# Kernel tuning notes

Measured on AMD Instinct MI355X. Metric: run time of the kernel, lower is better.

Reference implementation:

```python
import jax, jax.numpy as jnp
from jax import lax
import numpy as np

D_MODEL = 2048
BATCH = 4
SEQ = 8192
DEPTH = 4

GRID_W = 64
CTX_LEN = 256
HEAD_DIM = 128
ROPE_THETA = 10000.0

RET_HEADS = 4
RET_DIM = RET_HEADS * HEAD_DIM
RET_CHUNK = 128
SWA_HEADS = 6
SWA_KV_HEADS = 2
SWA_GROUP = SWA_HEADS // SWA_KV_HEADS
SWA_WINDOW = 128
SWA_BLOCK = 128
MLA_HEADS = 6
MLA_Q_RANK = 512
MLA_KV_RANK = 256
MLA_NOPE_DIM = 128
MLA_ROPE_DIM = 64
MLA_V_DIM = 128
MLA_Q_BLOCK = 128
MLA_SCALE = (MLA_NOPE_DIM + MLA_ROPE_DIM) ** -0.5

MIX_WIDTH = RET_DIM + SWA_HEADS * HEAD_DIM + MLA_HEADS * MLA_V_DIM
IN_SPLITS = (RET_DIM, RET_DIM, RET_DIM, RET_DIM,
             SWA_HEADS * HEAD_DIM, SWA_KV_HEADS * HEAD_DIM, SWA_KV_HEADS * HEAD_DIM,
             MLA_Q_RANK, MLA_KV_RANK, MLA_ROPE_DIM)
IN_WIDTH = 4 * RET_DIM + (SWA_HEADS + 2 * SWA_KV_HEADS) * HEAD_DIM + MLA_Q_RANK + MLA_KV_RANK + MLA_ROPE_DIM

D_FF = 5632
CONV_W = 3
N_MOD = 6
LN_EPS = 1e-5
RMS_EPS = 1e-6
NEG_INF = -1e30
DEEPNORM_ALPHA = (2 * DEPTH) ** 0.25
DEEPNORM_BETA = (8 * DEPTH) ** -0.25


def layer_norm(x, g, b):
    xf = x.astype(jnp.float32)
    mu = jnp.mean(xf, -1, keepdims=True)
    var = jnp.mean(jnp.square(xf - mu), -1, keepdims=True)
    return ((xf - mu) * lax.rsqrt(var + LN_EPS)).astype(x.dtype) * g + b


def rms_norm(x, g=None):
    xf = x.astype(jnp.float32)
    y = (xf * lax.rsqrt(jnp.mean(jnp.square(xf), -1, keepdims=True) + RMS_EPS)).astype(x.dtype)
    return y if g is None else y * g


def heads(t, n):
    return t.reshape(t.shape[:-1] + (n, t.shape[-1] // n))


def axial_rope_tables(n_tokens, dim):
    rows = n_tokens // GRID_W
    r, cc = jnp.meshgrid(jnp.arange(rows, dtype=jnp.float32), jnp.arange(GRID_W, dtype=jnp.float32), indexing="ij")
    r = r.reshape(-1)
    cc = cc.reshape(-1)
    n_freq = dim // 4
    inv = ROPE_THETA ** (-jnp.arange(n_freq, dtype=jnp.float32) / n_freq)
    ang_r = r[:, None] * inv
    ang_c = cc[:, None] * inv
    ang = jnp.concatenate([ang_r, ang_r, ang_c, ang_c], axis=-1)
    return jnp.cos(ang), jnp.sin(ang)


def apply_rope(x, cos, sin):
    nq = x.shape[-1] // 4
    xr = x.reshape(x.shape[:-1] + (2, 2, nq))
    rot = jnp.stack([-xr[..., 1, :], xr[..., 0, :]], axis=-2).reshape(x.shape)
    return x * cos[:, None, :].astype(x.dtype) + rot * sin[:, None, :].astype(x.dtype)


def retention_scan(q, k, v, log_gamma, state0):
    B, L, H, dk = q.shape
    dv = v.shape[-1]
    C = RET_CHUNK
    N = L // C
    dt = q.dtype
    qc = q.reshape(B, N, C, H, dk)
    kc = k.reshape(B, N, C, H, dk)
    vc = v.reshape(B, N, C, H, dv)
    pos = jnp.arange(C, dtype=jnp.float32)
    diff = pos[:, None] - pos[None, :]
    intra = jnp.where(diff >= 0, jnp.exp(log_gamma[:, None, None] * jnp.maximum(diff, 0.0)), 0.0).astype(dt)
    q_decay = jnp.exp(log_gamma[:, None] * (pos + 1.0)).astype(dt)
    k_decay = jnp.exp(log_gamma[:, None] * (C - 1.0 - pos)).astype(dt)
    chunk_decay = jnp.exp(log_gamma * C).astype(dt)[None, :, None, None]
    scores = jnp.einsum("bnihd,bnjhd->bnhij", qc, kc) * intra
    inner = jnp.einsum("bnhij,bnjhe->bnihe", scores, vc)
    kv = jnp.einsum("bnjhd,bnjhe,hj->nbhde", kc, vc, k_decay)

    def step(s, kv_n):
        return chunk_decay * s + kv_n, s

    s_final, s_in = lax.scan(step, state0, kv)
    cross = jnp.einsum("bnihd,nbhde,hi->bnihe", qc, s_in, q_decay)
    return (inner + cross).reshape(B, L, H, dv), s_final


def retention_bidir(q, k, v, lg_f, lg_b, s0_f, s0_b):
    out_f, s_f = retention_scan(q, k, v, lg_f, s0_f)
    out_b, s_b = retention_scan(q[:, ::-1], k[:, ::-1], v[:, ::-1], lg_b, s0_b)
    return out_f + out_b[:, ::-1], s_f, s_b


def softmax_with_sink(s, sink_kg):
    col = jnp.broadcast_to(sink_kg[:, :, None, None], s.shape[:-1] + (1,))
    p = jax.nn.softmax(jnp.concatenate([s, col], axis=-1), axis=-1)
    return p[..., :-1]


def swa_latent(q, k, v, k_ctx, v_ctx, sink_kg):
    B, L, H, d = q.shape
    Cb = SWA_BLOCK
    N = L // Cb
    qb = q.reshape(B, N, Cb, SWA_KV_HEADS, SWA_GROUP, d)

    def band(t):
        tp = jnp.pad(t, ((0, 0), (Cb, Cb), (0, 0), (0, 0))).reshape(B, N + 2, Cb, SWA_KV_HEADS, d)
        return jnp.concatenate([tp[:, :-2], tp[:, 1:-1], tp[:, 2:]], axis=2)

    kw, vw = band(k), band(v)
    scale = d ** -0.5
    s_loc = jnp.einsum("bnqkgd,bnskd->bnkgqs", qb, kw).astype(jnp.float32) * scale
    n_i = jnp.arange(N)[:, None, None]
    q_i = jnp.arange(Cb)[None, :, None]
    s_j = jnp.arange(3 * Cb)[None, None, :]
    key_pos = n_i * Cb + s_j - Cb
    valid = (jnp.abs(key_pos - (n_i * Cb + q_i)) <= SWA_WINDOW) & (key_pos >= 0) & (key_pos < L)
    s_loc = jnp.where(valid[None, :, None, None], s_loc, NEG_INF)
    s_ctx = jnp.einsum("bnqkgd,btkd->bnkgqt", qb, k_ctx).astype(jnp.float32) * scale
    p = softmax_with_sink(jnp.concatenate([s_loc, s_ctx], axis=-1), sink_kg).astype(v.dtype)
    out = (jnp.einsum("bnkgqs,bnskd->bnqkgd", p[..., :3 * Cb], vw)
           + jnp.einsum("bnkgqt,btkd->bnqkgd", p[..., 3 * Cb:], v_ctx))
    return out.reshape(B, L, H * d)


def swa_context(q, k, v, sink_kg):
    B, T, H, d = q.shape
    qg = q.reshape(B, T, SWA_KV_HEADS, SWA_GROUP, d)
    s = jnp.einsum("btkgd,bskd->bkgts", qg, k).astype(jnp.float32) * d ** -0.5
    p = softmax_with_sink(s, sink_kg).astype(v.dtype)
    return jnp.einsum("bkgts,bskd->btkgd", p, v).reshape(B, T, H * d)


def mla_project(cq, ckv, kr, q_norm, w_uq, kv_norm, w_ukv, cos, sin):
    B, L, _ = cq.shape
    q = (rms_norm(cq, q_norm) @ w_uq).reshape(B, L, MLA_HEADS, MLA_NOPE_DIM + MLA_ROPE_DIM)
    q_nope, q_rope = q[..., :MLA_NOPE_DIM], q[..., MLA_NOPE_DIM:]
    kv = (rms_norm(ckv, kv_norm) @ w_ukv).reshape(B, L, MLA_HEADS, MLA_NOPE_DIM + MLA_V_DIM)
    k_nope, v = kv[..., :MLA_NOPE_DIM], kv[..., MLA_NOPE_DIM:]
    k_rope = kr[:, :, None, :]
    if cos is not None:
        q_rope = apply_rope(q_rope, cos, sin)
        k_rope = apply_rope(k_rope, cos, sin)
    return q_nope, q_rope, k_nope, k_rope[:, :, 0], v


def mla_attend(q_nope, q_rope, k_nope, k_rope, v):
    s = (jnp.einsum("bqhd,bshd->bhqs", q_nope, k_nope)
         + jnp.einsum("bqhr,bsr->bhqs", q_rope, k_rope)).astype(jnp.float32) * MLA_SCALE
    p = jax.nn.softmax(s, axis=-1).astype(v.dtype)
    return jnp.einsum("bhqs,bshd->bqhd", p, v)


def mla_latent(qn, qr, kn, kr, v):
    B, L, H, _ = qn.shape
    N = L // MLA_Q_BLOCK

    def blocks(t):
        return jnp.moveaxis(t.reshape((B, N, MLA_Q_BLOCK) + t.shape[2:]), 1, 0)

    out = lax.map(lambda qs: mla_attend(qs[0], qs[1], kn, kr, v), (blocks(qn), blocks(qr)))
    return jnp.moveaxis(out, 0, 1).reshape(B, L, H * MLA_V_DIM)


def conv_ffn(h, w_up, conv_w, conv_b, w_down):
    L = h.shape[1]
    u, g = jnp.split(h @ w_up, 2, axis=-1)
    pad = CONV_W // 2
    gp = jnp.pad(g, ((0, 0), (pad, pad), (0, 0)))
    g = sum(gp[:, j:j + L] * conv_w[j] for j in range(CONV_W)) + conv_b
    return (jax.nn.silu(g) * u) @ w_down


def setup_inputs(seed: int = 0) -> dict:
    key = jax.random.key(seed)
    ks = jax.random.split(key, 24)
    f32 = jnp.float32

    def nrm(k, shape, scale):
        return jax.random.normal(k, shape, f32) * scale

    gam = 1.0 - 2.0 ** (-5.0 - np.arange(RET_HEADS))
    logit = jnp.asarray(np.log(gam / (1.0 - gam)), f32)
    return {
        "x": nrm(ks[0], (BATCH, SEQ, D_MODEL), 1.0),
        "c": nrm(ks[1], (BATCH, D_MODEL), 1.0),
        "ctx": nrm(ks[2], (BATCH, CTX_LEN, D_MODEL), 1.0),
        "c_ctx": nrm(ks[3], (D_MODEL,), 1.0),
        "ada_w": nrm(ks[4], (DEPTH, D_MODEL, N_MOD * D_MODEL), 0.5 * D_MODEL ** -0.5),
        "ada_b": nrm(ks[5], (DEPTH, N_MOD * D_MODEL), 0.02),
        "w_in": nrm(ks[6], (DEPTH, D_MODEL, IN_WIDTH), D_MODEL ** -0.5),
        "ret_decay_fwd": logit + nrm(ks[7], (DEPTH, RET_HEADS), 0.1),
        "ret_decay_bwd": logit + nrm(ks[8], (DEPTH, RET_HEADS), 0.1),
        "swa_sink": nrm(ks[9], (DEPTH, SWA_HEADS), 0.5),
        "mla_q_norm": 1.0 + nrm(ks[10], (DEPTH, MLA_Q_RANK), 0.02),
        "mla_w_uq": nrm(ks[11], (DEPTH, MLA_Q_RANK, MLA_HEADS * (MLA_NOPE_DIM + MLA_ROPE_DIM)), MLA_Q_RANK ** -0.5),
        "mla_kv_norm": 1.0 + nrm(ks[12], (DEPTH, MLA_KV_RANK), 0.02),
        "mla_w_ukv": nrm(ks[13], (DEPTH, MLA_KV_RANK, MLA_HEADS * (MLA_NOPE_DIM + MLA_V_DIM)), MLA_KV_RANK ** -0.5),
        "w_o": nrm(ks[14], (DEPTH, MIX_WIDTH, D_MODEL), DEEPNORM_BETA * MIX_WIDTH ** -0.5),
        "ln1_g": 1.0 + nrm(ks[15], (DEPTH, D_MODEL), 0.02),
        "ln1_b": nrm(ks[16], (DEPTH, D_MODEL), 0.02),
        "ffn_w_up": nrm(ks[17], (DEPTH, D_MODEL, 2 * D_FF), D_MODEL ** -0.5),
        "ffn_conv_w": nrm(ks[18], (DEPTH, CONV_W, D_FF), CONV_W ** -0.5),
        "ffn_conv_b": nrm(ks[19], (DEPTH, D_FF), 0.02),
        "ffn_w_down": nrm(ks[20], (DEPTH, D_FF, D_MODEL), DEEPNORM_BETA * D_FF ** -0.5),
        "ln2_g": 1.0 + nrm(ks[21], (DEPTH, D_MODEL), 0.02),
        "ln2_b": nrm(ks[22], (DEPTH, D_MODEL), 0.02),
    }


def reference(x, c, ctx, c_ctx, ada_w, ada_b, w_in, ret_decay_fwd, ret_decay_bwd, swa_sink,
              mla_q_norm, mla_w_uq, mla_kv_norm, mla_w_ukv, w_o, ln1_g, ln1_b,
              ffn_w_up, ffn_conv_w, ffn_conv_b, ffn_w_down, ln2_g, ln2_b):
    B, L, _ = x.shape
# ... rest of the reference not shown
```

## Files before the change

### kernel.hip

```cpp
#include <hip/hip_runtime.h>
#include <cstdio>
#include <cstdint>

#define LAS __attribute__((address_space(3)))
typedef unsigned short bf16_t;
typedef short bf16x8 __attribute__((ext_vector_type(8)));
typedef short s16x4 __attribute__((ext_vector_type(4)));
typedef float f32x4 __attribute__((ext_vector_type(4)));
typedef float f32x16 __attribute__((ext_vector_type(16)));
typedef unsigned u32x4 __attribute__((ext_vector_type(4)));
typedef unsigned u32x2 __attribute__((ext_vector_type(2)));

#ifndef MK_ONE_LAUNCH
#define MK_ONE_LAUNCH 1
#endif

constexpr int D = 2048, NB = 4, SEQ = 8192, DEPTH = 4, CTXL = 256;
constexpr int NLAT = NB * SEQ, NCTX = NB * CTXL, NROWS = NLAT + NCTX;
constexpr int INW = 4160, INWP = 4352, DFF = 5632, DFF2 = 11264;
constexpr int QUPW = 1152, QUPWP = 1280, KVUPW = 1536;
constexpr int NMOD = 6, MODW = NMOD * D;
constexpr float LN_EPS = 1e-5f, RMS_EPS = 1e-6f;
constexpr float ALPHA = 1.6817928305074292f;
constexpr float KSCALE = 0.08838834764831845f;
constexpr float LOG2E = 1.4426950408889634f;

constexpr size_t MiB = 1u << 20;
constexpr size_t WS_CTL = 0, CTL_BYTES = 1 * MiB;
constexpr size_t WS_MOD = 1 * MiB;
constexpr size_t WS_ROPE = 2 * MiB;
constexpr size_t WS_SM = 2 * MiB + 65536;
constexpr int SM_DECF = 0, SM_DECB = 16, SM_SINK = 32, SM_LN1G = 64, SM_LN1B = SM_LN1G + DEPTH * D, SM_LN2G = SM_LN1B + DEPTH * D, SM_LN2B = SM_LN2G + DEPTH * D,
              SM_CONVW = SM_LN2B + DEPTH * D, SM_CONVB = SM_CONVW + DEPTH * 3 * DFF, SM_END = SM_CONVB + DEPTH * DFF;
static_assert(WS_SM + (size_t)SM_END * 4 <= 3 * MiB, "small vectors");
constexpr size_t WS_RS = 3 * MiB;
constexpr size_t WS_W = 5 * MiB;
constexpr size_t W_IN = 0, W_UQ = W_IN + (size_t)INWP * D, W_UKV = W_UQ + (size_t)QUPWP * 512, W_O = W_UKV + (size_t)KVUPW * 256,
                 W_UP = W_O + (size_t)D * D, W_DN = W_UP + (size_t)DFF2 * D, W_LAYER = W_DN + (size_t)D * DFF;
constexpr size_t WS_X = WS_W + W_LAYER * 2 * DEPTH;
constexpr size_t WS_H = WS_X + (size_t)NROWS * D * 4;
constexpr size_t WS_Y = WS_H + (size_t)NROWS * D * 2;
constexpr size_t WS_PROJ = WS_Y + (size_t)NROWS * D * 2;
constexpr size_t WS_QUP = WS_PROJ + (size_t)NROWS * INW * 2;
constexpr size_t WS_KVUP = WS_QUP + (size_t)NROWS * QUPW * 2;
constexpr size_t WS_KVS = WS_KVUP + (size_t)NROWS * KVUPW * 2;
constexpr size_t WS_SIN = WS_KVS + (size_t)NB * 4 * 2 * 33 * 16384 * 4;
constexpr size_t WS_END = WS_SIN + (size_t)NB * 4 * 2 * 33 * 16384 * 2;
constexpr int FCH_LAT = 64 * 256, FCH_ROWS = FCH_LAT + NCTX;
constexpr size_t WS_ACT0 = WS_Y;
constexpr size_t WS_ACT1 = WS_ACT0 + (size_t)FCH_ROWS * DFF * 2;
constexpr int NGRP = FCH_ROWS / 64;
constexpr size_t WS_SB = WS_ACT1 + (size_t)FCH_LAT * DFF * 2;
static_assert(WS_SB + (size_t)2 * NGRP * 3 * DFF * 4 <= WS_QUP, "FFN overlay");
constexpr size_t WS_MIX = WS_QUP;
static_assert(WS_MIX >= WS_QUP && WS_MIX + (size_t)NROWS * D * 2 <= WS_END, "FFN overlay");
static_assert(WS_W % 256 == 0 && W_LAYER % 128 == 0 && WS_X % 256 == 0, "align");

constexpr int LDS_BYTES = 131072 + 512;

#define XB_TMO      128
#define XB_XCNT(j)  (256  + 64 * (j))
#define XB_XSUB(j)  (1280 + 64 * (j))
#define XB_XGEN(j)  (2304 + 64 * (j))
#define XB_TOP      3328
#define XB_TOPGEN   3392
#define XCD_BAR_WORDS 3456
#define XB_SPIN_CAP (1u << 20)

__device__ __forceinline__ unsigned xb_ld(unsigned* p)              { return __hip_atomic_load(p, __ATOMIC_RELAXED, __HIP_MEMORY_SCOPE_AGENT); }
__device__ __forceinline__ unsigned xb_add(unsigned* p, unsigned v) { return __hip_atomic_fetch_add(p, v, __ATOMIC_RELAXED, __HIP_MEMORY_SCOPE_AGENT); }
__device__ __forceinline__ unsigned xb_xcc_id() { return (unsigned)__builtin_amdgcn_s_getreg((3 << 11) | 20) & 0xFu; }
#define XB_SPIN(cond, bar) do { unsigned _sp = 0; while (cond) { __builtin_amdgcn_s_sleep(1); \
    if ((++_sp & 255u) == 0u) { if (xb_ld(&(bar)[XB_TMO])) break; if (_sp > XB_SPIN_CAP) { atomicAdd(&(bar)[XB_TMO], 1u); break; } } } } while (0)

struct XcdBarrier { unsigned* bar; unsigned x; volatile LAS unsigned* st; };

__device__ __forceinline__ XcdBarrier xcd_barrier_post(unsigned* bar, volatile LAS unsigned* st) {
    XcdBarrier b; b.bar = bar; b.x = xb_xcc_id(); b.st = st;
    if (threadIdx.x == 0) (void)xb_add(&bar[XB_XCNT(b.x)], 1u);
    return b;
}
__device__ __forceinline__ void xcd_barrier_complete(unsigned* bar, unsigned x, unsigned& nloc, unsigned& nx) {
    const unsigned G = gridDim.x * gridDim.y * gridDim.z;
    unsigned sum, cnt, mine, sp = 0u;
    for (;;) {
        sum = 0u; cnt = 0u; mine = 0u;
#pragma unroll
        for (unsigned j = 0; j < 16; ++j) { const unsigned c = xb_ld(&bar[XB_XCNT(j)]); sum += c; cnt += (c > 0u) ? 1u : 0u; mine = (j == x) ? c : mine; }
        if (sum == G) break;
        __builtin_amdgcn_s_sleep(1);
        if ((++sp & 255u) == 0u) { if (xb_ld(&bar[XB_TMO])) break; if (sp > XB_SPIN_CAP) { atomicAdd(&bar[XB_TMO], 1u); break; } }
// ... 142 lines not shown
            PG8_BAR; PG8_WAIT_L(0); PG8_MMA(1, 0, At, B0); PG8_BAR; PG8_SCHED;
            PG8_STAGE(PG8_SB(1, 1), b3 + hstepB, voffB);
            PG8_WAIT_V(6); PG8_BAR; PG8_MMA(1, 1, At, B1); PG8_BAR;
        }
        E(acc, cur, wr, wc, fr, fq); S.done(cur);
        if (!has_next) break;
#pragma unroll
        for (int a = 0; a < 2; ++a)
#pragma unroll
            for (int b = 0; b < 2; ++b)
#pragma unroll
                for (int m = 0; m < 4; ++m)
#pragma unroll
                    for (int n = 0; n < 2; ++n) acc[a][b][m][n] = (f32x4){0.f, 0.f, 0.f, 0.f};
        cur = nxt; cA = nA; cB = nB; ++ui;
    }
    PG8_WAIT_V(0);
    if (wr == 0) PG8_BAR;
    PG8_BAR;
#undef PG8_SA
#undef PG8_SB
#undef PG8_STAGE
#undef PG8_LDA
#undef PG8_LDB
#undef PG8_MMA
#undef PG8_WAIT_V
#undef PG8_WAIT_L
#undef PG8_BAR
#undef PG8_SCHED
}


struct EpiProj {
    bf16_t* P; float* RS; const float* thc; const float* ths; const float* tmc; const float* tms;
    __device__ __forceinline__ void operator()(const f32x4 (&acc)[2][2][4][2], const Unit& u, int wr, int wc, int fr, int fq) const {
        asm volatile("" : "+v"(fr), "+v"(fq));
        const int pn = u.pn; const bool lat = u.pm < 128;
        const int row0 = u.pm * BM + wr * 64 + fr;
        if (pn == 16) {
            if (wc < 2) {
#pragma unroll
                for (int ai = 0; ai < 2; ++ai)
#pragma unroll
                    for (int m = 0; m < 4; ++m) {
                        const int row = row0 + ai * HALF + m * 16; const f32x4 v0 = acc[ai][0][m][0], v1 = acc[ai][0][m][1]; f32x4 o0 = v0, o1 = v1;
                        if (lat) { const int pos = row & (SEQ - 1), tp = wc ? (pos & 63) : (pos >> 6);
                            const f32x4 c = *(const f32x4*)(tmc + tp * 16 + 4 * fq), s = *(const f32x4*)(tms + tp * 16 + 4 * fq);
                            o0 = v0 * c - v1 * s; o1 = v1 * c + v0 * s; }
                        bf16_t* rp = P + (size_t)row * INW + 4096 + 32 * wc + 4 * fq;
                        st_bf16x4(rp, o0); st_bf16x4(rp + 16, o1);
                        asm volatile("" ::: "memory");
                    }
            }
            return;
        }
        const bool roped = (pn < 4) || (pn >= 8 && pn < 12);
        if (roped) {
            const float sc = (pn == 2 || pn == 3) ? KSCALE : 1.0f;
            const int colb = pn * BM + 128 * (wc >> 1) + 64 * (wc & 1) + 8 * fq;
#pragma unroll
            for (int ai = 0; ai < 2; ++ai)
#pragma unroll
                for (int m = 0; m < 4; ++m) {
                    const int row = row0 + ai * HALF + m * 16; const int pos = row & (SEQ - 1), tp = (wc & 1) ? (pos & 63) : (pos >> 6);
                    u32x4 w0, w1;
#pragma unroll
                    for (int n = 0; n < 2; ++n) {
                        f32x4 c = (f32x4){1.f, 1.f, 1.f, 1.f}, s = (f32x4){0.f, 0.f, 0.f, 0.f};
                        if (lat) { c = *(const f32x4*)(thc + tp * 32 + 8 * fq + 4 * n); s = *(const f32x4*)(ths + tp * 32 + 8 * fq + 4 * n); }
                        const f32x4 v0 = acc[ai][0][m][n] * sc, v1 = acc[ai][1][m][n] * sc;
                        const f32x4 o0 = v0 * c - v1 * s, o1 = v1 * c + v0 * s;
                        w0[2 * n] = cvtpk(o0[0], o0[1]); w0[2 * n + 1] = cvtpk(o0[2], o0[3]); w1[2 * n] = cvtpk(o1[0], o1[1]); w1[2 * n + 1] = cvtpk(o1[2], o1[3]);
                    }
                    bf16_t* rp = P + (size_t)row * INW + colb;
                    *(u32x4*)rp = w0; *(u32x4*)(rp + 32) = w1;
                    asm volatile("" ::: "memory");
                }
            return;
        }
#pragma unroll
        for (int ai = 0; ai < 2; ++ai)
#pragma unroll
            for (int m = 0; m < 4; ++m) {
                const int row = row0 + ai * HALF + m * 16; bf16_t* rp = P + (size_t)row * INW + pn * BM + wc * 32 + 8 * fq; float ss = 0.f;
#pragma unroll
                for (int bj = 0; bj < 2; ++bj) { const f32x4 v0 = acc[ai][bj][m][0], v1 = acc[ai][bj][m][1];
                    u32x4 w; w[0] = cvtpk(v0[0], v0[1]); w[1] = cvtpk(v0[2], v0[3]); w[2] = cvtpk(v1[0], v1[1]); w[3] = cvtpk(v1[2], v1[3]);
                    *(u32x4*)(rp + bj * HALF) = w;
                    ss += ((v0[0] * v0[0] + v0[1] * v0[1]) + (v0[2] * v0[2] + v0[3] * v0[3])) + ((v1[0] * v1[0] + v1[1] * v1[1]) + (v1[2] * v1[2] + v1[3] * v1[3])); }
                if (pn >= 13 && pn <= 15) { ss += __shfl_xor(ss, 16); ss += __shfl_xor(ss, 32); if (fq == 0) RS[(size_t)row * 12 + (pn - 13) * 4 + wc] = ss; }
            }
    }
};
struct EpiQup {
    bf16_t* Q; const float* RS; const float* tmc; const float* tms;
    __device__ __forceinline__ void operator()(const f32x4 (&acc)[2][2][4][2], const Unit& u, int wr, int wc, int fr, int fq) const {
        asm volatile("" : "+v"(fr), "+v"(fq));
        const int pn = u.pn; const bool lat = u.pm < 128; const int row0 = u.pm * BM + wr * 64 + fr;
#pragma unroll
        for (int ai = 0; ai < 2; ++ai)
#pragma unroll
            for (int m = 0; m < 4; ++m) {
                const int row = row0 + ai * HALF + m * 16; const f32x4 r0 = *(const f32x4*)(RS + (size_t)row * 12), r1 = *(const f32x4*)(RS + (size_t)row * 12 + 4);
                const float rs = 1.0f / sqrtf(((r0[0] + r0[1]) + (r0[2] + r0[3]) + (r1[0] + r1[1]) + (r1[2] + r1[3])) * (1.0f / 512.0f) + RMS_EPS);
                const int pos = row & (SEQ - 1), tp = (wc & 1) ? (pos & 63) : (pos >> 6);
                const f32x4 c = *(const f32x4*)(tmc + tp * 16 + 4 * fq), s = *(const f32x4*)(tms + tp * 16 + 4 * fq);
#pragma unroll
                for (int bj = 0; bj < 2; ++bj) {
                    const int colb = pn * BM + bj * HALF + wc * 32; if (colb >= QUPW) continue;
                    const int c64 = 4 * pn + 2 * bj + (wc >> 1);
                    const f32x4 v0 = acc[ai][bj][m][0] * rs, v1 = acc[ai][bj][m][1] * rs; f32x4 o0 = v0, o1 = v1;
                    if (lat && (c64 % 3) == 2) { o0 = v0 * c - v1 * s; o1 = v1 * c + v0 * s; }
                    bf16_t* rp = Q + (size_t)row * QUPW + colb + 4 * fq; st_bf16x4(rp, o0); st_bf16x4(rp + 16, o1);
                }
                asm volatile("" ::: "memory");
            }
    }
};
struct EpiKvup {
    bf16_t* KV; const float* RS;
    __device__ __forceinline__ void operator()(const f32x4 (&acc)[2][2][4][2], const Unit& u, int wr, int wc, int fr, int fq) const {
        asm volatile("" : "+v"(fr), "+v"(fq));
        const int row0 = u.pm * BM + wr * 64 + fr;
#pragma unroll
        for (int ai = 0; ai < 2; ++ai)
#pragma unroll
            for (int m = 0; m < 4; ++m) {
                const int row = row0 + ai * HALF + m * 16; const f32x4 r0 = *(const f32x4*)(RS + (size_t)row * 12 + 8);
                const float rs = 1.0f / sqrtf(((r0[0] + r0[1]) + (r0[2] + r0[3])) * (1.0f / 256.0f) + RMS_EPS);
                bf16_t* rp = KV + (size_t)row * KVUPW + u.pn * BM + wc * 32 + 8 * fq;
#pragma unroll
                for (int bj = 0; bj < 2; ++bj) { const f32x4 v0 = acc[ai][bj][m][0] * rs, v1 = acc[ai][bj][m][1] * rs;
                    u32x4 w; w[0] = cvtpk(v0[0], v0[1]); w[1] = cvtpk(v0[2], v0[3]); w[2] = cvtpk(v1[0], v1[1]); w[3] = cvtpk(v1[2], v1[3]);
                    *(u32x4*)(rp + bj * HALF) = w; }
                asm volatile("" ::: "memory");
            }
    }
};
struct EpiMix {
    bf16_t* MIX; int chunk; int dry;
    __device__ __forceinline__ void operator()(const f32x4 (&acc)[2][2][4][2], const Unit& u, int wr, int wc, int fr, int fq) const {
        asm volatile("" : "+v"(fr), "+v"(fq));
        if (dry) { float s = 0.f;
#pragma unroll
            for (int ai = 0; ai < 2; ++ai)
#pragma unroll
                for (int bj = 0; bj < 2; ++bj)
#pragma unroll
                    for (int m = 0; m < 4; ++m)
#pragma unroll
                        for (int n = 0; n < 2; ++n) s += (acc[ai][bj][m][n][0] + acc[ai][bj][m][n][1]) + (acc[ai][bj][m][n][2] + acc[ai][bj][m][n][3]);
            if (s == 123456.789f) MIX[0] = (bf16_t)1; return; }
        const int pmg = chunk < 0 ? u.pm : (u.pm < 64 ? 64 * chunk + u.pm : 128 + (u.pm - 64));
        const int row0 = pmg * BM + wr * 64 + fr;
#pragma unroll
        for (int ai = 0; ai < 2; ++ai)
#pragma unroll
            for (int m = 0; m < 4; ++m) { bf16_t* rp = MIX + (size_t)(row0 + ai * HALF + m * 16) * D + u.pn * BM + wc * 32 + 8 * fq;
#pragma unroll
                for (int bj = 0; bj < 2; ++bj) { const f32x4 v0 = acc[ai][bj][m][0], v1 = acc[ai][bj][m][1];
                    u32x4 w; w[0] = cvtpk(v0[0], v0[1]); w[1] = cvtpk(v0[2], v0[3]); w[2] = cvtpk(v1[0], v1[1]); w[3] = cvtpk(v1[2], v1[3]);
                    *(u32x4*)(rp + bj * HALF) = w; } }
    }
};
struct EpiUpConv {
    bf16_t* ACTc; float* SB; const float* cw; const float* cb; int chunk;
    static __device__ __forceinline__ float lane_prev(float x) { return __builtin_bit_cast(float, __builtin_amdgcn_update_dpp(0, __builtin_bit_cast(int, x), 0x121, 0xf, 0xf, false)); }
    static __device__ __forceinline__ float lane_next(float x) { return __builtin_bit_cast(float, __builtin_amdgcn_update_dpp(0, __builtin_bit_cast(int, x), 0x12f, 0xf, 0xf, false)); }
// ... 228 lines not shown
        }
        if (t < 3) {
#pragma unroll
            for (int i = 0; i < 2; ++i) { const int j = 64 * (t + 1) + sr + 32 * i; kq[i] = *reinterpret_cast<const u32x4*>(Kg + (long)j * INW + sc); vq[i] = *reinterpret_cast<const bf16x8*>(Vg + (long)j * INW + sc); }
        }
        __syncthreads();
#define RKV_STEP(KS) do { \
        const s16x4 al_ = tr_read<v_rd_off(0, KS, 0)>(vbK), ah_ = tr_read<v_rd_off(0, KS, 1)>(vbK); \
        const s16x4 l0_ = tr_read<v_rd_off(0, KS, 0)>(vbV), h0_ = tr_read<v_rd_off(0, KS, 1)>(vbV), l1_ = tr_read<v_rd_off(1, KS, 0)>(vbV), h1_ = tr_read<v_rd_off(1, KS, 1)>(vbV); \
        const s16x4 l2_ = tr_read<v_rd_off(2, KS, 0)>(vbV), h2_ = tr_read<v_rd_off(2, KS, 1)>(vbV), l3_ = tr_read<v_rd_off(3, KS, 0)>(vbV), h3_ = tr_read<v_rd_off(3, KS, 1)>(vbV); \
        asm volatile("s_waitcnt lgkmcnt(0)" ::: "memory"); SBAR(); \
        const bf16x8 af_ = PKLH(al_, ah_); \
        acc[0] = __builtin_amdgcn_mfma_f32_32x32x16_bf16(af_, PKLH(l0_, h0_), acc[0], 0, 0, 0); \
        acc[1] = __builtin_amdgcn_mfma_f32_32x32x16_bf16(af_, PKLH(l1_, h1_), acc[1], 0, 0, 0); \
        acc[2] = __builtin_amdgcn_mfma_f32_32x32x16_bf16(af_, PKLH(l2_, h2_), acc[2], 0, 0, 0); \
        acc[3] = __builtin_amdgcn_mfma_f32_32x32x16_bf16(af_, PKLH(l3_, h3_), acc[3], 0, 0, 0); } while (0)
        RKV_STEP(0); RKV_STEP(1); RKV_STEP(2); RKV_STEP(3);
#undef RKV_STEP
    }
    float* outp = KVS + ((((size_t)bb * 4 + h) * 2 + dir) * 33 + n) * 16384;
#pragma unroll
    for (int r = 0; r < 16; ++r) { const int dk = 32 * ablk + crow(r, hi);
#pragma unroll
        for (int d = 0; d < 4; ++d) outp[dk * 128 + 32 * d + r32] = acc[d][r]; }
}

__device__ __forceinline__ void ret_scan(const float* KVS, bf16_t* SIN, const float* dec_f, const float* dec_b, int gtid, int gthreads) {
    for (int it = gtid; it < NB * 4 * 2 * 4096; it += gthreads) {
        const int e4 = it & 4095, dir = (it >> 12) & 1, h = (it >> 13) & 3, bb = it >> 15;
        const float lg2 = log2_sigmoid(dir ? dec_b[h] : dec_f[h]); const float cd = __builtin_amdgcn_exp2f(lg2 * 256.0f);
        const size_t base = ((((size_t)bb * 4 + h) * 2 + dir) * 33) * 16384 + (size_t)e4 * 4;
        f32x4 s = *(const f32x4*)(KVS + base + (size_t)32 * 16384);
        *(u32x2*)(SIN + base + (size_t)32 * 16384) = (u32x2){0u, 0u};
        f32x4 kva[8], kvb[8];
#define SCAN_N(i) (dir ? 31 - (i) : (i))
#define SCAN_LOAD(KV, NB) do { _Pragma("unroll") for (int q = 0; q < 8; ++q) KV[q] = *(const f32x4*)(KVS + base + (size_t)SCAN_N((NB) * 8 + q) * 16384); } while (0)
#define SCAN_FOLD(KV, NB) do { _Pragma("unroll") for (int q = 0; q < 8; ++q) { st_bf16x4(SIN + base + (size_t)SCAN_N((NB) * 8 + q) * 16384, s); s = s * cd + KV[q]; } } while (0)
        SCAN_LOAD(kva, 0);
        SCAN_LOAD(kvb, 1); SBAR(); SCAN_FOLD(kva, 0);
        SCAN_LOAD(kva, 2); SBAR(); SCAN_FOLD(kvb, 1);
        SCAN_LOAD(kvb, 3); SBAR(); SCAN_FOLD(kva, 2);
        SCAN_FOLD(kvb, 3);
#undef SCAN_N
#undef SCAN_LOAD
#undef SCAN_FOLD
    }
}

__device__ __forceinline__ void ret_out_unit(const bf16_t* PROJ, const bf16_t* SIN, bf16_t* Y, int bb, int h, int n, float lgf2, float lgb2, char* lds) {
    const int tid = otid(), wid = tid >> 6, lane = tid & 63, r32 = lane & 31, hi = lane >> 5;
    const int sr = tid >> 4, sc = (tid & 15) * 8, vst0 = v_st(sr, sc), vst1 = v_st(32 + sr, sc);
    const int kst0 = kswz<128>(sr, sc * 2), kst1 = kswz<128>(32 + sr, sc * 2);
    const long R0 = ret_row0(bb, n);
    const bf16_t* Qg = PROJ + R0 * INW + h * 128; const bf16_t* Kg = Qg + 512; const bf16_t* Vg = Qg + 1024; const bf16_t* Gg = Qg + 1536;
    char* K_lds = lds; char* V_lds = lds + 16384;
    const int vb0 = (int)(uintptr_t)V_lds + v_rd_base(lane);
    bf16x8 qr[8];
    const bf16_t* Qw = Qg + (long)(wid * 32 + r32) * INW + hi * 8;
#pragma unroll
    for (int d0 = 0; d0 < 8; ++d0) qr[d0] = *reinterpret_cast<const bf16x8*>(Qw + d0 * 16);
    f32x16 o[4] = {};
    const int iq = wid * 32 + r32;
    const bf16_t* S0 = SIN + ((((size_t)bb * 4 + h) * 2) * 33 + n) * 16384;
    bf16x8 kq[2], vq[2];
#pragma unroll
    for (int i = 0; i < 2; ++i) { const int j = sr + 32 * i; kq[i] = *reinterpret_cast<const bf16x8*>(Kg + (long)j * INW + sc); vq[i] = *reinterpret_cast<const bf16x8*>(Vg + (long)j * INW + sc); }
    for (int t = 0; t < 4; ++t) {
        __syncthreads();
#pragma unroll
        for (int i = 0; i < 2; ++i) { *(bf16x8*)(K_lds + (i ? kst1 : kst0)) = kq[i]; *(bf16x8*)(V_lds + (i ? vst1 : vst0)) = vq[i]; }
        if (t < 3) {
#pragma unroll
            for (int i = 0; i < 2; ++i) { const int j = 64 * (t + 1) + sr + 32 * i; kq[i] = *reinterpret_cast<const bf16x8*>(Kg + (long)j * INW + sc); vq[i] = *reinterpret_cast<const bf16x8*>(Vg + (long)j * INW + sc); }
        } else if (n != 32) {
#pragma unroll
            for (int i = 0; i < 2; ++i) vq[i] = *reinterpret_cast<const bf16x8*>(S0 + (sr + 32 * i) * 128 + sc);
        }
        __syncthreads();
// ... 240 lines not shown
    PH_BEGIN(1)
    {
        f32x4 va[8], vb[8];
#define G1_SRC(ROW) ((ROW) < NLAT ? p.in[I_X] + (size_t)(ROW) * D : p.in[I_CTX] + (size_t)((ROW) - NLAT) * D)
#define G1_LOAD(VA, ROW) do { const float* s_ = G1_SRC(ROW) + 4 * lane; _Pragma("unroll") for (int j = 0; j < 8; ++j) VA[j] = *(const f32x4*)(s_ + 256 * j); } while (0)
#define G1_STORE(VA, ROW) do { const float* mp_ = MOD + (size_t)mod_index(ROW) * MODW; \
        _Pragma("unroll") for (int j = 0; j < 8; ++j) { const int c = 4 * lane + 256 * j; \
            st_f16x4(XH + (size_t)(ROW) * D + c, VA[j]); \
            st_bf16x4(H + (size_t)(ROW) * D + c, VA[j] * (*(const f32x4*)(mp_ + D + c) + 1.0f) + *(const f32x4*)(mp_ + c)); } } while (0)
        int row = gw;
        if (row < NROWS) G1_LOAD(va, row);
        for (; row < NROWS; row += 2 * NGW) {
            if (row + NGW < NROWS) G1_LOAD(vb, row + NGW);
            SBAR();
            G1_STORE(va, row);
            if (row + NGW < NROWS) {
                if (row + 2 * NGW < NROWS) G1_LOAD(va, row + 2 * NGW);
                SBAR();
                G1_STORE(vb, row + NGW);
            }
        }
#undef G1_SRC
#undef G1_LOAD
#undef G1_STORE
    }
    PH_END

    for (int l = 0; l < DEPTH; ++l) {
        const bool last = (l == DEPTH - 1);
        const int nMfull = last ? 128 : 132;
        lcur = l;

        PH_BEGIN(2)
        for (int rep_ = 0; rep_ < NREP(0); ++rep_) { pg8::Gemm gm{H, wl + W_IN, D, D}; pg8::TileOrder S; S.init(132, INWP / 256, G, bid, -1);
          pg8::EpiProj E{PROJ, RS, thc, ths, tmc, tms};
          pg8::gemm_phase<pg8::EpiProj, pg8::TileOrder>(ldsl, gm, S, E); }
        PH_END

        PH_BEGIN(3)
        if (SUB(0)) for (int rep_ = 0; rep_ < NREP(1); ++rep_) { pg8::Gemm gm{PROJ + 3328, wl + W_UQ, INW, 512}; pg8::TileOrder S; S.init(132, QUPWP / 256, G, bid, -1);
          pg8::EpiQup E{QUP, RS, tmc, tms};
          pg8::gemm_phase<pg8::EpiQup, pg8::TileOrder>(ldsl, gm, S, E); }
        if (SUB(1)) for (int rep_ = 0; rep_ < NREP(2); ++rep_) { pg8::Gemm gm{PROJ + 3840, wl + W_UKV, INW, 256}; pg8::TileOrder S; S.init(132, KVUPW / 256, G, (G == 256) ? ((bid + 104) & 255) : bid, -1);
          pg8::EpiKvup E{KVUP, RS};
          pg8::gemm_phase<pg8::EpiKvup, pg8::TileOrder>(ldsl, gm, S, E); }
        if (SUB(2)) for (int rep_ = 0; rep_ < NREP(3); ++rep_) for (int u = (G == 256) ? ((bid + 80) & 255) : bid; u < NB * 4 * 33; u += G) {
            const int n = u % 33, h = (u / 33) & 3, bb = u / 132;
            const float lgf2 = log2_sigmoid(SM[SM_DECF + l * 4 + h]), lgb2 = log2_sigmoid(SM[SM_DECB + l * 4 + h]);
            ret_kv_unit(PROJ, KVS, bb, h, n, lgf2, lgb2, lds);
        }
        PH_END

        PH_BEGIN(4)
        if (SUB(3)) for (int rep_ = 0; rep_ < NREP(4); ++rep_) ret_scan(KVS, SIN, SM + SM_DECF + l * 4, SM + SM_DECB + l * 4, gtid, gthreads);
        if (SUB(4)) for (int rep_ = 0; rep_ < NREP(5); ++rep_) {
            const int nun = last ? 768 : 792;
            for (int u = bid; u < nun; u += G) {
                AttnArgs a;
                int bb, h, qrow;
                if (u < 768) { const int rnd = u / G, w_ = u % G; const int bh = (G == 256) ? (rnd * 8 + (w_ & 7)) : (u >> 5); const int qb = (G == 256) ? (w_ >> 3) : (u & 31); h = bh % 6; bb = bh / 6; qrow = bb * SEQ + qb * 256; a.nt = 132; a.seg0_tiles = 128; a.seg0_row = bb * SEQ; a.seg1_row = NLAT + bb * CTXL; }
                else { const int v = u - 768; h = v % 6; bb = v / 6; qrow = NLAT + bb * CTXL; a.nt = 4; a.seg0_tiles = 4; a.seg0_row = NLAT + bb * CTXL; a.seg1_row = a.seg0_row; }
                a.Q = QUP + (size_t)qrow * QUPW + h * 192; a.ldq = QUPW;
                a.K = KVUP + h * 256; a.ldk = KVUPW; a.KR = PROJ + 4096; a.ldkr = INW; a.V = KVUP + h * 256 + 128; a.ldv = KVUPW;
                a.O = Y + (size_t)qrow * D + 1280 + h * 128; a.ldo = D;
                a.qpos0 = 0; a.masked = 0; a.sink_l2 = 0.f; a.has_sink = 0; a.C = 0.07216878364870323f * LOG2E;
                attn_body<192>(a, lds);
            }
        }
        if (SUB(5)) for (int rep_ = 0; rep_ < NREP(6); ++rep_) {
            const int nun = last ? 768 : 792;
            for (int u = bid; u < nun; u += G) {
                AttnArgs a;
                int bb, h, qrow;
                if (u < 768) { const int rnd = u / G, w_ = u % G; const int bh = (G == 256) ? (rnd * 8 + (w_ & 7)) : (u >> 5); const int qb = (G == 256) ? (w_ >> 3) : (u & 31); h = bh % 6; bb = bh / 6; qrow = bb * SEQ + qb * 256; a.nt = 12; a.seg0_tiles = 4; a.seg0_row = NLAT + bb * CTXL; a.seg1_row = bb * SEQ + qb * 256 - 128; a.qpos0 = qb * 256; a.masked = 1; }
// ... 3 lines not shown
                a.K = PROJ + 2816 + kvh * 128; a.ldk = INW; a.KR = a.K; a.ldkr = INW; a.V = PROJ + 3072 + kvh * 128; a.ldv = INW;
                a.O = Y + (size_t)qrow * D + 512 + h * 128; a.ldo = D;
                a.sink_l2 = SM[SM_SINK + l * 6 + h] * LOG2E; a.has_sink = 1; a.C = KSCALE * LOG2E;
                attn_body<128>(a, lds);
            }
        }
        PH_END

        PH_BEGIN(5)
        for (int rep_ = 0; rep_ < NREP(7); ++rep_) for (int u = bid; u < NB * 4 * 33; u += G) {
            const int n = u % 33, h = (u / 33) & 3, bb = u / 132;
            if (last && n == 32) continue;
            const float lgf2 = log2_sigmoid(SM[SM_DECF + l * 4 + h]), lgb2 = log2_sigmoid(SM[SM_DECB + l * 4 + h]);
            ret_out_unit(PROJ, SIN, Y, bb, h, n, lgf2, lgb2, lds);
        }
        PH_END

        PH_BEGIN(6)
        for (int rep_ = 0; rep_ < NREP(10); ++rep_) { pg8::Gemm gm{Y, wl + W_O, D, D}; pg8::TileOrder S; S.init(nMfull, D / 256, G, bid, -1);
          pg8::EpiMix E{MIX, -1, rep_ + 1 < NREP(10)};
          pg8::gemm_phase<pg8::EpiMix, pg8::TileOrder>(ldsl, gm, S, E); }
        PH_END

        PH_BEGIN(7)
        ln_phase(XH, MIX, (float*)nullptr, XH, H, SM + SM_LN1G + l * D, SM + SM_LN1B + l * D, modl + 2 * D, modl + 4 * D, modl + 3 * D, last ? NLAT : NROWS, bid, G, lds);
        PH_END

#define FFN_UP(cc, nMc, skn, ski) for (int rep_ = 0; rep_ < NREP(8); ++rep_) { pg8::Gemm gm{H, wl + W_UP, D, D}; pg8::TileOrder S; S.init(nMc, DFF2 / 256, G, bid, cc, skn, ski); \
              pg8::EpiUpConv E{cc ? ACT1 : ACT0, SB, SM + SM_CONVW + (size_t)l * 3 * DFF, SM + SM_CONVB + (size_t)l * DFF, cc}; pg8::gemm_phase<pg8::EpiUpConv, pg8::TileOrder>(ldsl, gm, S, E); }
#define FFN_DOWN(cc, nMc) for (int rep_ = 0; rep_ < NREP(11); ++rep_) { pg8::Gemm gm{cc ? ACT1 : ACT0, wl + W_DN, DFF, DFF}; pg8::TileOrder S; S.init(nMc, D / 256, G, bid, -1); \
              pg8::EpiMix E{MIX, cc, rep_ + 1 < NREP(11)}; pg8::gemm_phase<pg8::EpiMix, pg8::TileOrder>(ldsl, gm, S, E); }
#define FFN_FIX(ACTc, nrows) { \
                const float* cw = SM + SM_CONVW + (size_t)l * 3 * DFF; \
                const int ngr = (nrows) / 64, nit = 2 * ngr * (DFF / 4); \
                for (int it0 = gtid; it0 < nit; it0 += 3 * gthreads) {              \
                    f32x4 zp[3], gn[3], wv[3], uv[3]; int row_[3], f_[3]; bool ok_[3]; \
                    _Pragma("unroll") for (int q = 0; q < 3; ++q) { const int it = it0 + q * gthreads; ok_[q] = it < nit; const int itc = ok_[q] ? it : 0; \
                        const int f = (itc % (DFF / 4)) * 4, gk = itc / (DFF / 4), kind = gk / ngr, gi = gk % ngr; \
                        const int rg = gi * 64, smask = rg < FCH_LAT ? (SEQ - 1) : (CTXL - 1); \
                        const bool edge = kind ? (((rg + 63) & smask) == smask) : ((rg & smask) == 0); ok_[q] = ok_[q] && !edge; \
                        const int gnb = edge ? gi : (kind ? gi + 1 : gi - 1); \
                        const float* sp = SB + ((size_t)(kind * NGRP + gi) * 3) * DFF + f; \
                        const float* np_ = SB + ((size_t)((1 - kind) * NGRP + gnb) * 3 + 2) * DFF + f; \
                        zp[q] = *(const f32x4*)sp; uv[q] = *(const f32x4*)(sp + DFF); gn[q] = *(const f32x4*)np_; wv[q] = *(const f32x4*)(cw + (kind ? 2 * DFF : 0) + f); \
                        row_[q] = rg + (kind ? 63 : 0); f_[q] = f; } \
                    SBAR(); \
                    _Pragma("unroll") for (int q = 0; q < 3; ++q) if (ok_[q]) { const f32x4 z = zp[q] + wv[q] * gn[q]; const f32x4 uu = uv[q]; \
                        u32x2 ow; ow[0] = cvtpk(silu_f(z[0]) * uu[0], silu_f(z[1]) * uu[1]); ow[1] = cvtpk(silu_f(z[2]) * uu[2], silu_f(z[3]) * uu[3]); \
                        *(u32x2*)((ACTc) + (size_t)row_[q] * DFF + f_[q]) = ow; } } }
        {
            const int nM0 = last ? 64 : 68, rows0 = last ? FCH_LAT : FCH_ROWS;
            const int skn = last ? 0 : 32;
            PH_BEGIN(8)
            FFN_UP(0, nM0, 0, 0)
            PH_END
            PH_BEGIN(9)
            FFN_FIX(ACT0, rows0)
            PH_END
            PH_BEGIN(10)
            FFN_DOWN(0, nM0)
            FFN_UP(1, 64, skn, 8)
            PH_END
            PH_BEGIN(11)
            FFN_FIX(ACT1, FCH_LAT)
            PH_END
            PH_BEGIN(12)
            FFN_DOWN(1, 64)
            PH_END
        }
#undef FFN_UP
#undef FFN_DOWN
#undef FFN_FIX

        PH_BEGIN(13)
        { const float* modn = MOD + (size_t)(last ? l : l + 1) * 5 * MODW;
          ln_phase(XH, MIX, last ? p.out : (float*)nullptr, XH, last ? (bf16_t*)nullptr : H, SM + SM_LN2G + l * D, SM + SM_LN2B + l * D, modl + 5 * D, modn + D, modn, last ? NLAT : NROWS, bid, G, lds); }
        PH_END
    }
#undef PH_BEGIN
#undef PH_END
}

// ... 30 lines not shown
```

Baseline: 18.20 ms.

## Stage rotary tables in LDS and hoist per-row epilogue loads

Result: no change. 18.13 ms (-0.4%).

```diff
diff --git a/kernel.hip b/kernel.hip
--- a/kernel.hip
+++ b/kernel.hip
@@ -56,7 +56,8 @@
 static_assert(WS_MIX >= WS_QUP && WS_MIX + (size_t)NROWS * D * 2 <= WS_END, "FFN overlay");
 static_assert(WS_W % 256 == 0 && W_LAYER % 128 == 0 && WS_X % 256 == 0, "align");
 
-constexpr int LDS_BYTES = 131072 + 512;
+constexpr int LDS_TAB = 131072 + 512;
+constexpr int LDS_BYTES = LDS_TAB + 24576;
 
 #define XB_TMO      128
 #define XB_XCNT(j)  (256  + 64 * (j))
@@ -265,7 +266,7 @@
 
 
 struct EpiProj {
-    bf16_t* P; float* RS; const float* thc; const float* ths; const float* tmc; const float* tms;
+    bf16_t* P; float* RS; const float* thc; const float* ths; const float* tmc; const float* tms; const LAS float* lthc; const LAS float* lths;
     __device__ __forceinline__ void operator()(const f32x4 (&acc)[2][2][4][2], const Unit& u, int wr, int wc, int fr, int fq) const {
         asm volatile("" : "+v"(fr), "+v"(fq));
         const int pn = u.pn; const bool lat = u.pm < 128;
@@ -291,24 +292,31 @@
         if (roped) {
             const float sc = (pn == 2 || pn == 3) ? KSCALE : 1.0f;
             const int colb = pn * BM + 128 * (wc >> 1) + 64 * (wc & 1) + 8 * fq;
-#pragma unroll
-            for (int ai = 0; ai < 2; ++ai)
+            const bool colax = (wc & 1) != 0;
+#pragma unroll
+            for (int ai = 0; ai < 2; ++ai) {
+                f32x4 rc[2], rsn[2];
+#pragma unroll
+                for (int n = 0; n < 2; ++n) { rc[n] = (f32x4){1.f, 1.f, 1.f, 1.f}; rsn[n] = (f32x4){0.f, 0.f, 0.f, 0.f}; }
+                if (lat && !colax) { const int tp = (((u.pm * BM + wr * 64 + ai * HALF) & (SEQ - 1)) >> 6);
+#pragma unroll
+                    for (int n = 0; n < 2; ++n) { rc[n] = *(const f32x4*)(thc + tp * 32 + 8 * fq + 4 * n); rsn[n] = *(const f32x4*)(ths + tp * 32 + 8 * fq + 4 * n); } }
 #pragma unroll
                 for (int m = 0; m < 4; ++m) {
-                    const int row = row0 + ai * HALF + m * 16; const int pos = row & (SEQ - 1), tp = (wc & 1) ? (pos & 63) : (pos >> 6);
+                    const int row = row0 + ai * HALF + m * 16;
                     u32x4 w0, w1;
 #pragma unroll
                     for (int n = 0; n < 2; ++n) {
-                        f32x4 c = (f32x4){1.f, 1.f, 1.f, 1.f}, s = (f32x4){0.f, 0.f, 0.f, 0.f};
-                        if (lat) { c = *(const f32x4*)(thc + tp * 32 + 8 * fq + 4 * n); s = *(const f32x4*)(ths + tp * 32 + 8 * fq + 4 * n); }
+                        f32x4 c = rc[n], s = rsn[n];
+                        if (lat && colax) { c = *(const LAS f32x4*)(lthc + (16 * m + fr) * 32 + 8 * fq + 4 * n); s = *(const LAS f32x4*)(lths + (16 * m + fr) * 32 + 8 * fq + 4 * n); }
                         const f32x4 v0 = acc[ai][0][m][n] * sc, v1 = acc[ai][1][m][n] * sc;
                         const f32x4 o0 = v0 * c - v1 * s, o1 = v1 * c + v0 * s;
                         w0[2 * n] = cvtpk(o0[0], o0[1]); w0[2 * n + 1] = cvtpk(o0[2], o0[3]); w1[2 * n] = cvtpk(o1[0], o1[1]); w1[2 * n + 1] = cvtpk(o1[2], o1[3]);
                     }
                     bf16_t* rp = P + (size_t)row * INW + colb;
                     *(u32x4*)rp = w0; *(u32x4*)(rp + 32) = w1;
-                    asm volatile("" ::: "memory");
                 }
+            }
             return;
         }
 #pragma unroll
@@ -326,18 +334,25 @@
     }
 };
 struct EpiQup {
-    bf16_t* Q; const float* RS; const float* tmc; const float* tms;
+    bf16_t* Q; const float* RS; const float* tmc; const float* tms; const LAS float* ltmc; const LAS float* ltms;
     __device__ __forceinline__ void operator()(const f32x4 (&acc)[2][2][4][2], const Unit& u, int wr, int wc, int fr, int fq) const {
         asm volatile("" : "+v"(fr), "+v"(fq));
         const int pn = u.pn; const bool lat = u.pm < 128; const int row0 = u.pm * BM + wr * 64 + fr;
-#pragma unroll
-        for (int ai = 0; ai < 2; ++ai)
+        const bool colax = (wc & 1) != 0;
+#pragma unroll
+        for (int ai = 0; ai < 2; ++ai) {
+            float rsv[4]; f32x4 rc = (f32x4){1.f, 1.f, 1.f, 1.f}, rsn = (f32x4){0.f, 0.f, 0.f, 0.f};
+            { f32x4 r0[4], r1[4];
+#pragma unroll
+              for (int m = 0; m < 4; ++m) { const float* rp_ = RS + (size_t)(row0 + ai * HALF + m * 16) * 12; r0[m] = *(const f32x4*)rp_; r1[m] = *(const f32x4*)(rp_ + 4); }
+              if (lat && !colax) { const int tp = (((u.pm * BM + wr * 64 + ai * HALF) & (SEQ - 1)) >> 6); rc = *(const f32x4*)(tmc + tp * 16 + 4 * fq); rsn = *(const f32x4*)(tms + tp * 16 + 4 * fq); }
+#pragma unroll
+              for (int m = 0; m < 4; ++m) rsv[m] = 1.0f / sqrtf(((r0[m][0] + r0[m][1]) + (r0[m][2] + r0[m][3]) + (r1[m][0] + r1[m][1]) + (r1[m][2] + r1[m][3])) * (1.0f / 512.0f) + RMS_EPS); }
 #pragma unroll
             for (int m = 0; m < 4; ++m) {
-                const int row = row0 + ai * HALF + m * 16; const f32x4 r0 = *(const f32x4*)(RS + (size_t)row * 12), r1 = *(const f32x4*)(RS + (size_t)row * 12 + 4);
-                const float rs = 1.0f / sqrtf(((r0[0] + r0[1]) + (r0[2] + r0[3]) + (r1[0] + r1[1]) + (r1[2] + r1[3])) * (1.0f / 512.0f) + RMS_EPS);
-                const int pos = row & (SEQ - 1), tp = (wc & 1) ? (pos & 63) : (pos >> 6);
-                const f32x4 c = *(const f32x4*)(tmc + tp * 16 + 4 * fq), s = *(const f32x4*)(tms + tp * 16 + 4 * fq);
+                const int row = row0 + ai * HALF + m * 16; const float rs = rsv[m];
+                f32x4 c = rc, s = rsn;
+                if (lat && colax) { c = *(const LAS f32x4*)(ltmc + (16 * m + fr) * 16 + 4 * fq); s = *(const LAS f32x4*)(ltms + (16 * m + fr) * 16 + 4 * fq); }
 #pragma unroll
                 for (int bj = 0; bj < 2; ++bj) {
                     const int colb = pn * BM + bj * HALF + wc * 32; if (colb >= QUPW) continue;
@@ -346,8 +361,8 @@
                     if (lat && (c64 % 3) == 2) { o0 = v0 * c - v1 * s; o1 = v1 * c + v0 * s; }
                     bf16_t* rp = Q + (size_t)row * QUPW + colb + 4 * fq; st_bf16x4(rp, o0); st_bf16x4(rp + 16, o1);
                 }
-                asm volatile("" ::: "memory");
             }
+        }
     }
 };
 struct EpiKvup {
@@ -355,18 +370,26 @@
     __device__ __forceinline__ void operator()(const f32x4 (&acc)[2][2][4][2], const Unit& u, int wr, int wc, int fr, int fq) const {
         asm volatile("" : "+v"(fr), "+v"(fq));
         const int row0 = u.pm * BM + wr * 64 + fr;
+        float rsv[2][4];
+        { f32x4 r0[2][4];
+#pragma unroll
+          for (int ai = 0; ai < 2; ++ai)
+#pragma unroll
+              for (int m = 0; m < 4; ++m) r0[ai][m] = *(const f32x4*)(RS + (size_t)(row0 + ai * HALF + m * 16) * 12 + 8);
+#pragma unroll
+          for (int ai = 0; ai < 2; ++ai)
+#pragma unroll
+              for (int m = 0; m < 4; ++m) rsv[ai][m] = 1.0f / sqrtf(((r0[ai][m][0] + r0[ai][m][1]) + (r0[ai][m][2] + r0[ai][m][3])) * (1.0f / 256.0f) + RMS_EPS); }
 #pragma unroll
         for (int ai = 0; ai < 2; ++ai)
 #pragma unroll
             for (int m = 0; m < 4; ++m) {
-                const int row = row0 + ai * HALF + m * 16; const f32x4 r0 = *(const f32x4*)(RS + (size_t)row * 12 + 8);
-                const float rs = 1.0f / sqrtf(((r0[0] + r0[1]) + (r0[2] + r0[3])) * (1.0f / 256.0f) + RMS_EPS);
+                const int row = row0 + ai * HALF + m * 16; const float rs = rsv[ai][m];
                 bf16_t* rp = KV + (size_t)row * KVUPW + u.pn * BM + wc * 32 + 8 * fq;
 #pragma unroll
                 for (int bj = 0; bj < 2; ++bj) { const f32x4 v0 = acc[ai][bj][m][0] * rs, v1 = acc[ai][bj][m][1] * rs;
                     u32x4 w; w[0] = cvtpk(v0[0], v0[1]); w[1] = cvtpk(v0[2], v0[3]); w[2] = cvtpk(v1[0], v1[1]); w[3] = cvtpk(v1[2], v1[3]);
                     *(u32x4*)(rp + bj * HALF) = w; }
-                asm volatile("" ::: "memory");
             }
     }
 };
@@ -661,18 +684,14 @@
         const size_t base = ((((size_t)bb * 4 + h) * 2 + dir) * 33) * 16384 + (size_t)e4 * 4;
         f32x4 s = *(const f32x4*)(KVS + base + (size_t)32 * 16384);
         *(u32x2*)(SIN + base + (size_t)32 * 16384) = (u32x2){0u, 0u};
-        f32x4 kva[8], kvb[8];
-#define SCAN_N(i) (dir ? 31 - (i) : (i))
-#define SCAN_LOAD(KV, NB) do { _Pragma("unroll") for (int q = 0; q < 8; ++q) KV[q] = *(const f32x4*)(KVS + base + (size_t)SCAN_N((NB) * 8 + q) * 16384); } while (0)
-#define SCAN_FOLD(KV, NB) do { _Pragma("unroll") for (int q = 0; q < 8; ++q) { st_bf16x4(SIN + base + (size_t)SCAN_N((NB) * 8 + q) * 16384, s); s = s * cd + KV[q]; } } while (0)
-        SCAN_LOAD(kva, 0);
-        SCAN_LOAD(kvb, 1); SBAR(); SCAN_FOLD(kva, 0);
-        SCAN_LOAD(kva, 2); SBAR(); SCAN_FOLD(kvb, 1);
-        SCAN_LOAD(kvb, 3); SBAR(); SCAN_FOLD(kva, 2);
-        SCAN_FOLD(kvb, 3);
-#undef SCAN_N
-#undef SCAN_LOAD
-#undef SCAN_FOLD
+        for (int nb = 0; nb < 4; ++nb) {
+            f32x4 kv[8];
+#pragma unroll
+            for (int q = 0; q < 8; ++q) { const int n = dir ? 31 - (nb * 8 + q) : nb * 8 + q; kv[q] = *(const f32x4*)(KVS + base + (size_t)n * 16384); }
+#pragma unroll
+            for (int q = 0; q < 8; ++q) { const int n = dir ? 31 - (nb * 8 + q) : nb * 8 + q;
+                st_bf16x4(SIN + base + (size_t)n * 16384, s); s = s * cd + kv[q]; }
+        }
     }
 }
 
@@ -979,14 +998,16 @@
         lcur = l;
 
         PH_BEGIN(2)
+        { LAS float* lt_ = (LAS float*)(ldsl + LDS_TAB); for (int i = tid; i < 2048; i += 512) { lt_[i] = thc[i]; lt_[2048 + i] = ths[i]; } __syncthreads(); }
         for (int rep_ = 0; rep_ < NREP(0); ++rep_) { pg8::Gemm gm{H, wl + W_IN, D, D}; pg8::TileOrder S; S.init(132, INWP / 256, G, bid, -1);
-          pg8::EpiProj E{PROJ, RS, thc, ths, tmc, tms};
+          pg8::EpiProj E{PROJ, RS, thc, ths, tmc, tms, (const LAS float*)(ldsl + LDS_TAB), (const LAS float*)(ldsl + LDS_TAB + 8192)};
           pg8::gemm_phase<pg8::EpiProj, pg8::TileOrder>(ldsl, gm, S, E); }
         PH_END
 
         PH_BEGIN(3)
+        { LAS float* lt_ = (LAS float*)(ldsl + LDS_TAB + 16384); for (int i = tid; i < 1024; i += 512) { lt_[i] = tmc[i]; lt_[1024 + i] = tms[i]; } __syncthreads(); }
         if (SUB(0)) for (int rep_ = 0; rep_ < NREP(1); ++rep_) { pg8::Gemm gm{PROJ + 3328, wl + W_UQ, INW, 512}; pg8::TileOrder S; S.init(132, QUPWP / 256, G, bid, -1);
-          pg8::EpiQup E{QUP, RS, tmc, tms};
+          pg8::EpiQup E{QUP, RS, tmc, tms, (const LAS float*)(ldsl + LDS_TAB + 16384), (const LAS float*)(ldsl + LDS_TAB + 20480)};
           pg8::gemm_phase<pg8::EpiQup, pg8::TileOrder>(ldsl, gm, S, E); }
         if (SUB(1)) for (int rep_ = 0; rep_ < NREP(2); ++rep_) { pg8::Gemm gm{PROJ + 3840, wl + W_UKV, INW, 256}; pg8::TileOrder S; S.init(132, KVUPW / 256, G, (G == 256) ? ((bid + 104) & 255) : bid, -1);
           pg8::EpiKvup E{KVUP, RS};
@@ -1056,22 +1077,17 @@
               pg8::EpiMix E{MIX, cc, rep_ + 1 < NREP(11)}; pg8::gemm_phase<pg8::EpiMix, pg8::TileOrder>(ldsl, gm, S, E); }
 #define FFN_FIX(ACTc, nrows) { \
                 const float* cw = SM + SM_CONVW + (size_t)l * 3 * DFF; \
-                const int ngr = (nrows) / 64, nit = 2 * ngr * (DFF / 4); \
-                for (int it0 = gtid; it0 < nit; it0 += 3 * gthreads) {              \
-                    f32x4 zp[3], gn[3], wv[3], uv[3]; int row_[3], f_[3]; bool ok_[3]; \
-                    _Pragma("unroll") for (int q = 0; q < 3; ++q) { const int it = it0 + q * gthreads; ok_[q] = it < nit; const int itc = ok_[q] ? it : 0; \
-                        const int f = (itc % (DFF / 4)) * 4, gk = itc / (DFF / 4), kind = gk / ngr, gi = gk % ngr; \
-                        const int rg = gi * 64, smask = rg < FCH_LAT ? (SEQ - 1) : (CTXL - 1); \
-                        const bool edge = kind ? (((rg + 63) & smask) == smask) : ((rg & smask) == 0); ok_[q] = ok_[q] && !edge; \
-                        const int gnb = edge ? gi : (kind ? gi + 1 : gi - 1); \
-                        const float* sp = SB + ((size_t)(kind * NGRP + gi) * 3) * DFF + f; \
-                        const float* np_ = SB + ((size_t)((1 - kind) * NGRP + gnb) * 3 + 2) * DFF + f; \
-                        zp[q] = *(const f32x4*)sp; uv[q] = *(const f32x4*)(sp + DFF); gn[q] = *(const f32x4*)np_; wv[q] = *(const f32x4*)(cw + (kind ? 2 * DFF : 0) + f); \
-                        row_[q] = rg + (kind ? 63 : 0); f_[q] = f; } \
-                    SBAR(); \
-                    _Pragma("unroll") for (int q = 0; q < 3; ++q) if (ok_[q]) { const f32x4 z = zp[q] + wv[q] * gn[q]; const f32x4 uu = uv[q]; \
-                        u32x2 ow; ow[0] = cvtpk(silu_f(z[0]) * uu[0], silu_f(z[1]) * uu[1]); ow[1] = cvtpk(silu_f(z[2]) * uu[2], silu_f(z[3]) * uu[3]); \
-                        *(u32x2*)((ACTc) + (size_t)row_[q] * DFF + f_[q]) = ow; } } }
+                const int ngr = (nrows) / 64; \
+                for (int it = gtid; it < 2 * ngr * (DFF / 4); it += gthreads) { \
+                    const int f = (it % (DFF / 4)) * 4, gk = it / (DFF / 4), kind = gk / ngr, gi = gk % ngr; \
+                    const int rg = gi * 64, smask = rg < FCH_LAT ? (SEQ - 1) : (CTXL - 1); \
+                    const bool edge = kind ? (((rg + 63) & smask) == smask) : ((rg & smask) == 0); \
+                    if (edge) continue; \
+                    const float* sp = SB + ((size_t)(kind * NGRP + gi) * 3) * DFF + f; \
+                    const float* np_ = SB + ((size_t)((1 - kind) * NGRP + (kind ? gi + 1 : gi - 1)) * 3 + 2) * DFF + f; \
+                    const f32x4 z = *(const f32x4*)sp + *(const f32x4*)(cw + (kind ? 2 * DFF : 0) + f) * *(const f32x4*)np_; const f32x4 uu = *(const f32x4*)(sp + DFF); \
+                    u32x2 ow; ow[0] = cvtpk(silu_f(z[0]) * uu[0], silu_f(z[1]) * uu[1]); ow[1] = cvtpk(silu_f(z[2]) * uu[2], silu_f(z[3]) * uu[3]); \
+                    *(u32x2*)((ACTc) + (size_t)(rg + (kind ? 63 : 0)) * DFF + f) = ow; } }
         {
             const int nM0 = last ? 64 : 68, rows0 = last ? FCH_LAT : FCH_ROWS;
             const int skn = last ? 0 : 32;
```
